# Kernel optimization log

Measured on AMD Instinct MI355X. Metric: run time of the kernel, lower is better.

## Reference

```python
"""One inference step (1 layer) of a hybrid streaming encoder: parallel mLSTM + RG-LRU branches
merged by per-channel sigmoid gates (Griffin-style), each branch widened with a SiLU gate path,
pre-RMSNorm with adaLN shift/scale/gate from a per-sequence conditioning vector, final RMSNorm.

Inputs:
  x_prompt (BATCH, SEQ, D_MODEL)            first SEQ frames of BATCH new streams (positions 0..SEQ-1)
  x_sample (DEC_BATCH, DEC_SEQ, D_MODEL)    next frames of DEC_BATCH running streams (positions PAST_LEN..)
  c_prompt (BATCH, D_MODEL), c_sample (DEC_BATCH, D_MODEL)   conditioning vectors
  state_C    (DEPTH, DEC_BATCH, H_A, DH_A, DH_A)  mLSTM matrix memory (stabilised, layout [v, k])
  state_n    (DEPTH, DEC_BATCH, H_A, DH_A)        mLSTM normaliser
  state_m    (DEPTH, DEC_BATCH, H_A)              mLSTM running-max stabiliser
  state_h    (DEPTH, DEC_BATCH, D_B)              RG-LRU hidden state
  state_conv (DEPTH, DEC_BATCH, CONV_W-1, D_B)    last CONV_W-1 inputs of the RG-LRU causal conv (oldest first)
  then the weights (leading DEPTH axis, except g_final).
Output tuple:
  (y_prompt (BATCH,SEQ,D_MODEL), y_sample (DEC_BATCH,DEC_SEQ,D_MODEL),
   C_p (DEPTH,BATCH,H_A,DH_A,DH_A), n_p (DEPTH,BATCH,H_A,DH_A), m_p (DEPTH,BATCH,H_A),
   h_p (DEPTH,BATCH,D_B), conv_p (DEPTH,BATCH,CONV_W-1,D_B),
   C_s, n_s, m_s, h_s, conv_s  (same layouts with DEC_BATCH))
"""
import jax, jax.numpy as jnp
from jax import lax
import numpy as np

D_MODEL = 1024
BATCH = 16
SEQ = 2048
DEPTH = 1
DEC_BATCH = 8
DEC_SEQ = 16
PAST_LEN = 2048

CHUNK = 64
D_A = 1024
H_A = 4
DH_A = D_A // H_A
D_B = 1024
NB_B = 8
BS_B = D_B // NB_B
CONV_W = 4
LRU_C = 8.0
EPS = 1e-6
SPLITS = [D_A, D_A, D_A, D_A, D_A, H_A, H_A, D_B, D_B]
D_IN = sum(SPLITS)


def _rmsnorm(x, g):
    xf = x.astype(jnp.float32)
    y = xf * lax.rsqrt(jnp.mean(xf * xf, axis=-1, keepdims=True) + EPS)
    return (y * g.astype(jnp.float32)).astype(x.dtype)


def _mlstm_block(state, inp):
    C, n, m = state
    q, k, v, ig, lf = inp
    L = q.shape[2]
    b = jnp.cumsum(lf, axis=-1)
    causal = jnp.tril(jnp.ones((L, L), dtype=bool))
    logw = b[..., :, None] - b[..., None, :] + ig[..., None, :]
    logw = jnp.where(causal, logw, -jnp.inf)
    m_inter = b + m[..., None]
    m_t = jnp.maximum(m_inter, jnp.max(logw, axis=-1))
    w = jnp.exp(logw - m_t[..., None])
    s_inter = jnp.exp(m_inter - m_t)
    wqk = w * jnp.einsum('bhqd,bhsd->bhqs', q, k)
    num = s_inter[..., None] * jnp.einsum('bhvk,bhqk->bhqv', C, q) + jnp.einsum('bhqs,bhsv->bhqv', wqk, v)
    den = s_inter * jnp.einsum('bhk,bhqk->bhq', n, q) + jnp.sum(wqk, axis=-1)
    h = num / jnp.maximum(jnp.abs(den), jnp.exp(-m_t))[..., None]
    m_end = m_t[..., -1]
    decay_prev = jnp.exp(b[..., -1] + m - m_end)
    ws = jnp.exp(b[..., -1:] - b + ig - m_end[..., None])
    C_new = decay_prev[..., None, None] * C + jnp.einsum('bhs,bhsv,bhsk->bhvk', ws, v, k)
    n_new = decay_prev[..., None] * n + jnp.einsum('bhs,bhsk->bhk', ws, k)
    return (C_new, n_new, m_end), h


def _mlstm(q, k, v, ig, lf, state, chunk):
    B, L = q.shape[0], q.shape[1]
    nc = L // chunk

    def to_blocks(t):
        t = t.reshape((B, nc, chunk) + t.shape[2:])
        return jnp.moveaxis(jnp.moveaxis(t, 1, 0), 3, 2)

    xs = (to_blocks(q), to_blocks(k), to_blocks(v), to_blocks(ig), to_blocks(lf))
    state_out, h = lax.scan(_mlstm_block, state, xs)
    h = jnp.transpose(h, (1, 0, 3, 2, 4)).reshape(B, L, H_A, DH_A)
    return h, state_out


def _rglru(xb, conv_buf, h0, conv_w, conv_b, w_ra, b_ra, w_rx, b_rx, lam, start_pos):
    B, L = xb.shape[0], xb.shape[1]
    xpad = jnp.concatenate([conv_buf.astype(xb.dtype), xb], axis=1)
    xc = conv_b + xpad[:, 0:L] * conv_w[0]
    for j in range(1, CONV_W):
        xc = xc + xpad[:, j:j + L] * conv_w[j]
    new_buf = xpad[:, -(CONV_W - 1):]
    xc = xc.astype(jnp.float32)
    blk = xc.reshape(B, L, NB_B, BS_B)
    r = jax.nn.sigmoid(jnp.einsum('blni,nij->blnj', blk, w_ra.astype(jnp.float32)).reshape(B, L, D_B) + b_ra)
    i = jax.nn.sigmoid(jnp.einsum('blni,nij->blnj', blk, w_rx.astype(jnp.float32)).reshape(B, L, D_B) + b_rx)
    log_a = -LRU_C * r * jax.nn.softplus(-lam.astype(jnp.float32))
    a = jnp.exp(log_a)
    mult = jnp.sqrt(-jnp.expm1(2.0 * log_a))
    pos = jnp.arange(L) + start_pos
    mult = jnp.where((pos == 0)[None, :, None], 1.0, mult)
    bt = mult * i * xc
    bt = bt.at[:, 0].add(a[:, 0] * h0.astype(jnp.float32))

    def combine(e1, e2):
        a1, b1 = e1
        a2, b2 = e2
        return a1 * a2, a2 * b1 + b2

    _, h = lax.associative_scan(combine, (a, bt), axis=1)
    return h, h[:, -1], new_buf


def _layer(x, c, st, lw, start_pos, chunk):
    (w_mod, b_mod, g_norm, w_in, b_if, g_head, conv_w, conv_b, w_ra, b_ra, w_rx, b_rx, lam,
     w_gate, b_gate, w_out_a, w_out_b, w_o) = lw
    C0, n0, m0, h0, buf0 = st
    B, L = x.shape[0], x.shape[1]
    mod = c @ w_mod + b_mod
    shift, scale, gate = mod[:, :D_MODEL], mod[:, D_MODEL:2 * D_MODEL], mod[:, 2 * D_MODEL:]
    u = _rmsnorm(x, g_norm) * (1.0 + scale[:, None]) + shift[:, None]
    proj = u @ w_in
    idx = [int(s) for s in np.cumsum(SPLITS)[:-1]]
    q, k, v, o, z_a, ig, fg, xb, z_b = jnp.split(proj, idx, axis=-1)
    f32 = jnp.float32
    qh = q.astype(f32).reshape(B, L, H_A, DH_A)
    kh = k.astype(f32).reshape(B, L, H_A, DH_A) * (DH_A ** -0.5)
    vh = v.astype(f32).reshape(B, L, H_A, DH_A)
    ig = ig.astype(f32) + b_if[:H_A].astype(f32)
    lf = jax.nn.log_sigmoid(fg.astype(f32) + b_if[H_A:].astype(f32))
    h_a, (C1, n1, m1) = _mlstm(qh, kh, vh, ig, lf, (C0.astype(f32), n0.astype(f32), m0.astype(f32)), chunk)
    h_a = h_a * lax.rsqrt(jnp.mean(h_a * h_a, axis=-1, keepdims=True) + EPS)
    h_a = h_a.reshape(B, L, D_A) * g_head.astype(f32)
    y_a = (jax.nn.silu(z_a.astype(f32)) * jax.nn.sigmoid(o.astype(f32)) * h_a).astype(x.dtype)
    h_b, h1, buf1 = _rglru(xb, buf0, h0, conv_w, conv_b, w_ra, b_ra, w_rx, b_rx, lam, start_pos)
    y_b = (jax.nn.silu(z_b.astype(f32)) * h_b).astype(x.dtype)
    g = jax.nn.sigmoid(u @ w_gate + b_gate)
    merged = g[..., :D_MODEL] * (y_a @ w_out_a) + g[..., D_MODEL:] * (y_b @ w_out_b)
    y = x + gate[:, None] * (merged @ w_o)
    return y, (C1, n1, m1, h1.astype(x.dtype), buf1)


def setup_inputs(seed: int = 0) -> dict:
    key = jax.random.key(seed)
    ks = jax.random.split(key, 32)
    nrm = jax.random.normal
    D = D_MODEL
    u_lam = jax.random.uniform(ks[20], (DEPTH, D_B), minval=0.9, maxval=0.999)
    a_base = u_lam ** (1.0 / LRU_C)
    lam = jnp.log(a_base) - jnp.log1p(-a_base)
    b_if = jnp.concatenate([-1.0 + 0.1 * nrm(ks[21], (DEPTH, H_A)),
                            3.0 + 0.5 * nrm(ks[22], (DEPTH, H_A))], axis=-1)
    return {
        "x_prompt": nrm(ks[0], (BATCH, SEQ, D)),
        "x_sample": nrm(ks[1], (DEC_BATCH, DEC_SEQ, D)),
        "c_prompt": nrm(ks[2], (BATCH, D)),
        "c_sample": nrm(ks[3], (DEC_BATCH, D)),
        "state_C": 0.1 * nrm(ks[4], (DEPTH, DEC_BATCH, H_A, DH_A, DH_A)),
        "state_n": 0.1 * nrm(ks[5], (DEPTH, DEC_BATCH, H_A, DH_A)),
        "state_m": nrm(ks[6], (DEPTH, DEC_BATCH, H_A)),
        "state_h": 0.5 * nrm(ks[7], (DEPTH, DEC_BATCH, D_B)),
        "state_conv": nrm(ks[8], (DEPTH, DEC_BATCH, CONV_W - 1, D_B)),
        "w_mod": 0.5 * D ** -0.5 * nrm(ks[9], (DEPTH, D, 3 * D)),
        "b_mod": 0.01 * nrm(ks[10], (DEPTH, 3 * D)),
        "g_norm": 1.0 + 0.01 * nrm(ks[11], (DEPTH, D)),
        "w_in": D ** -0.5 * nrm(ks[12], (DEPTH, D, D_IN)),
        "b_if": b_if,
        "g_head": 1.0 + 0.01 * nrm(ks[13], (DEPTH, D_A)),
        "conv_w": CONV_W ** -0.5 * nrm(ks[14], (DEPTH, CONV_W, D_B)),
        "conv_b": 0.01 * nrm(ks[15], (DEPTH, D_B)),
        "w_ra": BS_B ** -0.5 * nrm(ks[16], (DEPTH, NB_B, BS_B, BS_B)),
        "b_ra": 0.01 * nrm(ks[17], (DEPTH, D_B)),
        "w_rx": BS_B ** -0.5 * nrm(ks[18], (DEPTH, NB_B, BS_B, BS_B)),
        "b_rx": 0.01 * nrm(ks[19], (DEPTH, D_B)),
        "lam": lam,
        "w_gate": D ** -0.5 * nrm(ks[23], (DEPTH, D, 2 * D)),
        "b_gate": 0.01 * nrm(ks[24], (DEPTH, 2 * D)),
        "w_out_a": D_A ** -0.5 * nrm(ks[25], (DEPTH, D_A, D)),
        "w_out_b": D_B ** -0.5 * nrm(ks[26], (DEPTH, D_B, D)),
        "w_o": D ** -0.5 * nrm(ks[27], (DEPTH, D, D)),
        "g_final": 1.0 + 0.01 * nrm(ks[28], (D,)),
    }


def reference(x_prompt, x_sample, c_prompt, c_sample, state_C, state_n, state_m, state_h, state_conv,
              w_mod, b_mod, g_norm, w_in, b_if, g_head, conv_w, conv_b, w_ra, b_ra, w_rx, b_rx, lam,
              w_gate, b_gate, w_out_a, w_out_b, w_o, g_final):
    f32 = jnp.float32
    Bp = x_prompt.shape[0]
    zero_state = (jnp.zeros((Bp, H_A, DH_A, DH_A), f32), jnp.zeros((Bp, H_A, DH_A), f32),
                  jnp.zeros((Bp, H_A), f32), jnp.zeros((Bp, D_B), x_prompt.dtype),
                  jnp.zeros((Bp, CONV_W - 1, D_B), x_prompt.dtype))
    xp, xs = x_prompt, x_sample
    new_p = [[], [], [], [], []]
    new_s = [[], [], [], [], []]
    for l in range(DEPTH):
        lw = (w_mod[l], b_mod[l], g_norm[l], w_in[l], b_if[l], g_head[l], conv_w[l], conv_b[l],
              w_ra[l], b_ra[l], w_rx[l], b_rx[l], lam[l], w_gate[l], b_gate[l],
              w_out_a[l], w_out_b[l], w_o[l])
        xp, sp = _layer(xp, c_prompt, zero_state, lw, 0, CHUNK)
        xs, ss = _layer(xs, c_sample, (state_C[l], state_n[l], state_m[l], state_h[l], state_conv[l]),
                        lw, PAST_LEN, x_sample.shape[1])
        for j in range(5):
            new_p[j].append(sp[j])
            new_s[j].append(ss[j])
    y_prompt = _rmsnorm(xp, g_final)
    y_sample = _rmsnorm(xs, g_final)
    C_p, n_p, m_p, h_p, conv_p = [jnp.stack(t, axis=0) for t in new_p]
    C_s, n_s, m_s, h_s, conv_s = [jnp.stack(t, axis=0) for t in new_s]
    return (y_prompt, y_sample, C_p, n_p, m_p, h_p, conv_p, C_s, n_s, m_s, h_s, conv_s)
```

## Files before the change

kernel.hip:

```cpp
#include <hip/hip_runtime.h>
#include <hip/hip_cooperative_groups.h>
#include <cstdio>
#include <cstdint>
namespace cg = cooperative_groups;

#ifndef GEMM_DRAIN
#define GEMM_DRAIN 0
#endif
#ifndef SYNC_PROBE
#define SYNC_PROBE 0
#endif
#ifndef MK_ONE_LAUNCH
#define MK_ONE_LAUNCH 1
#endif

#define LAS __attribute__((address_space(3)))
typedef unsigned short bf16_t;
typedef short bf16x8 __attribute__((ext_vector_type(8)));
typedef short s16x4 __attribute__((ext_vector_type(4)));
typedef float f32x4 __attribute__((ext_vector_type(4)));
typedef unsigned u32x4 __attribute__((ext_vector_type(4)));
typedef unsigned u32x2 __attribute__((ext_vector_type(2)));

constexpr int DM = 1024, NTP = 32768, NTS = 128, NTT = NTP + NTS, SEQ = 2048, DSEQ = 16;
// ... 167 lines not shown
#define XB_XSUB(j)  (1280 + 64 * (j))
#define XB_XGEN(j)  (2304 + 64 * (j))
#define XB_TOP      3328
#define XB_TOPGEN   3392
#define XCD_BAR_WORDS 3456
#define XB_SPIN_CAP (1u << 18)

__device__ __forceinline__ unsigned xb_ld(unsigned* p)              { return __hip_atomic_load(p, __ATOMIC_RELAXED, __HIP_MEMORY_SCOPE_AGENT); }
__device__ __forceinline__ unsigned xb_add(unsigned* p, unsigned v) { return __hip_atomic_fetch_add(p, v, __ATOMIC_RELAXED, __HIP_MEMORY_SCOPE_AGENT); }
__device__ __forceinline__ unsigned xb_xcc_id() { return (unsigned)__builtin_amdgcn_s_getreg((3 << 11) | 20) & 0xFu; }
#define XB_SPIN(cond, bar) do { unsigned _sp = 0; while (cond) { __builtin_amdgcn_s_sleep(1); \
    if ((++_sp & 255u) == 0u) { if (xb_ld(&(bar)[XB_TMO])) break; if (_sp > XB_SPIN_CAP) { atomicAdd(&(bar)[XB_TMO], 1u); break; } } } } while (0)

struct XcdBarrier {
    unsigned* bar; unsigned x;
    volatile LAS unsigned* st;
};

__device__ __forceinline__ XcdBarrier xcd_barrier_post(unsigned* bar, volatile LAS unsigned* st) {
    XcdBarrier b; b.bar = bar; b.x = xb_xcc_id(); b.st = st;
    if (threadIdx.x == 0) (void)xb_add(&bar[XB_XCNT(b.x)], 1u);
    return b;
}
__device__ __forceinline__ void xcd_barrier_complete(unsigned* bar, unsigned x, unsigned& nloc, unsigned& nx) {
    const unsigned G = gridDim.x * gridDim.y * gridDim.z;
    unsigned sum, cnt, mine, sp = 0u;
    for (;;) {
        sum = 0u; cnt = 0u; mine = 0u;
#pragma unroll
        for (unsigned j = 0; j < 16; ++j) { const unsigned c = xb_ld(&bar[XB_XCNT(j)]); sum += c; cnt += (c > 0u) ? 1u : 0u; mine = (j == x) ? c : mine; }
        if (sum == G) break;
        __builtin_amdgcn_s_sleep(1);
        if ((++sp & 255u) == 0u) { if (xb_ld(&bar[XB_TMO])) break; if (sp > XB_SPIN_CAP) { atomicAdd(&bar[XB_TMO], 1u); break; } }
    }
    nloc = mine > 0u ? mine : 1u; nx = cnt > 0u ? cnt : 1u;
}

__device__ __forceinline__ void xcd_barrier(const XcdBarrier& b) {
    asm volatile("s_waitcnt vmcnt(0)" ::: "memory");
    __syncthreads();
    if (threadIdx.x == 0) {
        unsigned* bar = b.bar;
        __builtin_amdgcn_s_waitcnt(0);
        unsigned nloc = b.st[0], nx = b.st[1];
        if (nloc == 0u) { xcd_barrier_complete(bar, b.x, nloc, nx); b.st[0] = nloc; b.st[1] = nx; }
        const unsigned old = xb_add(&bar[XB_XSUB(b.x)], 1u);
        const unsigned gen = old / nloc;
        if (old + 1u == (gen + 1u) * nloc) {
            __builtin_amdgcn_fence(__ATOMIC_RELEASE, "agent");
            asm volatile("s_waitcnt vmcnt(0)" ::: "memory");
            const unsigned og = xb_add(&bar[XB_TOP], 1u);
            const unsigned tg = og / nx;
            if (og + 1u == (tg + 1u) * nx) xb_add(&bar[XB_TOPGEN], 1u);
            else XB_SPIN(xb_ld(&bar[XB_TOPGEN]) == tg, bar);
            __builtin_amdgcn_fence(__ATOMIC_ACQUIRE, "agent");
            xb_add(&bar[XB_XGEN(b.x)], 1u);
            asm volatile("s_waitcnt vmcnt(0)" ::: "memory");
        } else {
            XB_SPIN(xb_ld(&bar[XB_XGEN(b.x)]) == gen, bar);
            __builtin_amdgcn_fence(__ATOMIC_ACQUIRE, "agent");
            asm volatile("s_waitcnt vmcnt(0)" ::: "memory");
        }
    }
    __syncthreads();
}


struct TV { bf16_t* big; bf16_t* sm; };
__device__ __forceinline__ bf16_t* tv_tile(const TV& t, int pm) { return pm < 128 ? t.big + (size_t)pm * 256 * DM : t.sm; }
__device__ __forceinline__ bf16_t* tv_row(const TV& t, int row) { return row < NTP ? t.big + (size_t)row * DM : t.sm + (size_t)(row - NTP) * DM; }

struct Epi1 {
    static constexpr bool PERM = true;
    __device__ __forceinline__ void mid(f32x4 (&)[2][2][4][2], const pg8::Unit&, int, int, int, LAS unsigned char*) const {}
    TV Q, K, V, OG, XB, SZB, GA, GB; const float* b_gate;
    __device__ __forceinline__ void operator()(f32x4 (&acc)[2][2][4][2], const pg8::Unit& u, int wr, int wc, int fr, int fq, LAS unsigned char* lds) const {
        const int pn = u.pn; int type, colt; TV tv; const float* bias = nullptr;
        if (pn < 4) { type = 0; tv = Q; colt = pn * 256; }
        else if (pn < 8) { type = 1; tv = K; colt = (pn - 4) * 256; }
        else if (pn < 12) { type = 0; tv = V; colt = (pn - 8) * 256; }
        else if (pn < 20) { type = 2; tv = OG; colt = (pn - 12) * 128; }
        else if (pn < 24) { type = 0; tv = XB; colt = (pn - 20) * 256; }
        else if (pn < 28) { type = 3; tv = SZB; colt = (pn - 24) * 256; }
        else if (pn < 32) { type = 4; tv = GA; colt = (pn - 28) * 256; bias = b_gate + colt; }
        else { type = 4; tv = GB; colt = (pn - 32) * 256; bias = b_gate + 1024 + colt; }
        bf16_t* base = tv_tile(tv, u.pm);
        const int nai = (u.pm < 128) ? 2 : 1;
        const int cl = wc * 32 + 8 * fq;
        if (type == 2) {
#pragma unroll
            for (int ai = 0; ai < 2; ++ai) if (ai < nai)
#pragma unroll
                for (int m = 0; m < 4; ++m) {
                    bf16_t* rowp = base + (size_t)(ai * 128 + wr * 64 + m * 16 + fr) * DM + colt + cl;
                    float v[8];
#pragma unroll
                    for (int n = 0; n < 2; ++n)
#pragma unroll
                        for (int j = 0; j < 4; ++j) { const float o = acc[ai][0][m][n][j], z = acc[ai][1][m][n][j]; v[n * 4 + j] = sigm(o) * z * sigm(z); }
                    u32x4 w; w.x = pg8::cvt_pk_bf16(v[0], v[1]); w.y = pg8::cvt_pk_bf16(v[2], v[3]); w.z = pg8::cvt_pk_bf16(v[4], v[5]); w.w = pg8::cvt_pk_bf16(v[6], v[7]);
                    *(u32x4*)rowp = w;
                }
        } else if (type == 4) {
            f32x4 bv[2][2];
#pragma unroll
            for (int bj = 0; bj < 2; ++bj)
#pragma unroll
                for (int n = 0; n < 2; ++n) bv[bj][n] = *(const f32x4*)(bias + bj * 128 + cl + 4 * n);
#pragma unroll
            for (int ai = 0; ai < 2; ++ai) if (ai < nai)
#pragma unroll
                for (int m = 0; m < 4; ++m) {
                    bf16_t* rowp = base + (size_t)(ai * 128 + wr * 64 + m * 16 + fr) * DM + colt + cl;
#pragma unroll
                    for (int bj = 0; bj < 2; ++bj) {
                        float v[8];
#pragma unroll
                        for (int n = 0; n < 2; ++n)
#pragma unroll
                            for (int j = 0; j < 4; ++j) v[n * 4 + j] = sigm(acc[ai][bj][m][n][j] + bv[bj][n][j]);
                        u32x4 w; w.x = pg8::cvt_pk_bf16(v[0], v[1]); w.y = pg8::cvt_pk_bf16(v[2], v[3]); w.z = pg8::cvt_pk_bf16(v[4], v[5]); w.w = pg8::cvt_pk_bf16(v[6], v[7]);
                        *(u32x4*)(rowp + bj * 128) = w;
                    }
                }
        } else {
            const float sc = (type == 1) ? 0.0625f : 1.0f; const bool silu = (type == 3);
#pragma unroll
            for (int ai = 0; ai < 2; ++ai) if (ai < nai)
#pragma unroll
                for (int m = 0; m < 4; ++m) {
                    bf16_t* rowp = base + (size_t)(ai * 128 + wr * 64 + m * 16 + fr) * DM + colt + cl;
#pragma unroll
                    for (int bj = 0; bj < 2; ++bj) {
                        float v[8];
#pragma unroll
                        for (int n = 0; n < 2; ++n)
#pragma unroll
                            for (int j = 0; j < 4; ++j) { float x = acc[ai][bj][m][n][j] * sc; if (silu) x = x * sigm(x); v[n * 4 + j] = x; }
                        u32x4 w; w.x = pg8::cvt_pk_bf16(v[0], v[1]); w.y = pg8::cvt_pk_bf16(v[2], v[3]); w.z = pg8::cvt_pk_bf16(v[4], v[5]); w.w = pg8::cvt_pk_bf16(v[6], v[7]);
                        *(u32x4*)(rowp + bj * 128) = w;
                    }
                }
        }
        ACC_ZERO(acc);
    }
};
struct Prob1 { TV U; const bf16_t* W;
    __device__ __forceinline__ const char* a(const pg8::Unit& u) const { return (const char*)tv_tile(U, u.pm); }
    __device__ __forceinline__ const char* b(const pg8::Unit& u) const { return (const char*)(W + (size_t)u.pn * 256 * DM); } };

struct Epi2 {
    static constexpr bool PERM = true;
    __device__ __forceinline__ void mid(f32x4 (&acc)[2][2][4][2], const pg8::Unit& u, int t, int wr, int fr, LAS unsigned char* lds) const {
        if (u.sub != 0 || t == 0 || (t & 3) != 0) return;
        const int hd = t >> 2;
        const LAS float* RS = (const LAS float*)(lds + RS_OFF) + u.slot * 1024;
#pragma unroll
        for (int ai = 0; ai < 2; ++ai)
#pragma unroll
            for (int m = 0; m < 4; ++m) { const int rl = ai * 128 + wr * 64 + m * 16 + fr;
                const float ratio = RS[rl * 4 + hd - 1] * __builtin_amdgcn_rcpf(RS[rl * 4 + hd]);
#pragma unroll
                for (int bj = 0; bj < 2; ++bj)
#pragma unroll
                    for (int n = 0; n < 2; ++n) acc[ai][bj][m][n] = acc[ai][bj][m][n] * ratio; }
    }
    TV GA, GB, MG;
    __device__ __forceinline__ void operator()(f32x4 (&acc)[2][2][4][2], const pg8::Unit& u, int wr, int wc, int fr, int fq, LAS unsigned char* lds) const {
        const bf16_t* ga = tv_tile(GA, u.pm); const bf16_t* gb = tv_tile(GB, u.pm); bf16_t* mg = tv_tile(MG, u.pm);
        {
            int t_ = threadIdx.x; asm volatile("" : "+v"(t_));
            const unsigned off0 = (unsigned)(((t_ >> 6) * 32 + (t_ & 63) / 4) << 11) + (unsigned)((t_ & 3) << 7);
            const char* gbt = (const char*)(gb + u.pn * 256); const char* gat = (const char*)(ga + u.pn * 256);
#pragma unroll
            for (int q = 0; q < 2; ++q) { __builtin_amdgcn_global_load_lds((const unsigned*)(gbt + off0 + q * 32768u), (LAS unsigned*)(lds + PF_OFF), 16, 0, 0);
                if (u.sub == 0) __builtin_amdgcn_global_load_lds((const unsigned*)(gat + off0 + q * 32768u), (LAS unsigned*)(lds + PF_OFF), 16, 0, 0); }
        }
        const int nai = (u.pm < 128) ? 2 : 1;
        const int col0 = u.pn * 256 + wc * 32 + 8 * fq;
#pragma unroll
        for (int ai = 0; ai < 2; ++ai) if (ai < nai)
#pragma unroll
            for (int m = 0; m < 4; ++m) {
                const size_t ro = (size_t)(ai * 128 + wr * 64 + m * 16 + fr) * DM + col0;
                const float rs3 = ((const LAS float*)(lds + RS_OFF))[u.slot * 1024 + (ai * 128 + wr * 64 + m * 16 + fr) * 4 + 3];
#pragma unroll
                for (int bj = 0; bj < 2; ++bj) {
                    const u32x4 gbw = *(const u32x4*)(gb + ro + bj * 128);
                    float gbv[8] = {bflo(gbw.x), bfhi(gbw.x), bflo(gbw.y), bfhi(gbw.y), bflo(gbw.z), bfhi(gbw.z), bflo(gbw.w), bfhi(gbw.w)};
                    if (u.sub == 0) {
                        const u32x4 gaw = *(const u32x4*)(ga + ro + bj * 128);
                        float gav[8] = {bflo(gaw.x), bfhi(gaw.x), bflo(gaw.y), bfhi(gaw.y), bflo(gaw.z), bfhi(gaw.z), bflo(gaw.w), bfhi(gaw.w)};
#pragma unroll
                        for (int n = 0; n < 2; ++n)
#pragma unroll
                            for (int j = 0; j < 4; ++j) acc[ai][bj][m][n][j] *= rs3 * gav[n * 4 + j] * __builtin_amdgcn_rcpf(fmaxf(gbv[n * 4 + j], 1e-30f));
                    } else {
                        float v[8];
#pragma unroll
                        for (int n = 0; n < 2; ++n)
#pragma unroll
                            for (int j = 0; j < 4; ++j) v[n * 4 + j] = acc[ai][bj][m][n][j] * fmaxf(gbv[n * 4 + j], 1e-30f);
                        u32x4 w; w.x = pg8::cvt_pk_bf16(v[0], v[1]); w.y = pg8::cvt_pk_bf16(v[2], v[3]); w.z = pg8::cvt_pk_bf16(v[4], v[5]); w.w = pg8::cvt_pk_bf16(v[6], v[7]);
                        *(u32x4*)(mg + ro + bj * 128) = w;
                    }
                }
            }
        if (u.sub == 1) ACC_ZERO(acc);
    }
};
struct Prob2 { TV YA, YB; const bf16_t* WA; const bf16_t* WB;
    __device__ __forceinline__ const char* a(const pg8::Unit& u) const { return (const char*)tv_tile(u.sub ? YB : YA, u.pm); }
    __device__ __forceinline__ const char* b(const pg8::Unit& u) const { return (const char*)((u.sub ? WB : WA) + (size_t)u.pn * 256 * DM); } };

struct Epi3 {
    static constexpr bool PERM = true;
    __device__ __forceinline__ void mid(f32x4 (&)[2][2][4][2], const pg8::Unit&, int, int, int, LAS unsigned char*) const {}
    const float* xp; bf16_t* yb; const float* modg; float* rowss;
    __device__ __forceinline__ void operator()(f32x4 (&acc)[2][2][4][2], const pg8::Unit& u, int wr, int wc, int fr, int fq, LAS unsigned char* lds) const {
        const int col0 = u.pn * 256 + wc * 32 + 8 * fq;
        const float* xb = xp + (size_t)u.pm * 256 * DM;
        int t_ = threadIdx.x; asm volatile("" : "+v"(t_));
        const int rl_ = (t_ >> 8) * 64 + (t_ & 15);
        {
            const char* xt = (const char*)(xb + u.pn * 256);
            const unsigned off0 = (unsigned)(((t_ >> 6) * 32 + (t_ & 63) / 8) << 12) + (unsigned)((t_ & 7) << 7);
#pragma unroll
            for (int q = 0; q < 4; ++q) __builtin_amdgcn_global_load_lds((const unsigned*)(xt + off0 + q * 32768u), (LAS unsigned*)(lds + PF_OFF), 16, 0, 0);
        }
        bf16_t* ob = yb + (size_t)u.pm * 256 * DM;
        const float* gp = modg + (u.pm >> 3) * DM + col0;
#pragma unroll
        for (int ai = 0; ai < 2; ++ai)
#pragma unroll
            for (int m = 0; m < 4; ++m) {
                const int rl = ai * 128 + wr * 64 + m * 16 + fr;
                const size_t ro = (size_t)rl * DM + col0;
                float ss = 0.f;
#pragma unroll
                for (int bj = 0; bj < 2; ++bj) {
                    const f32x4 y0 = *(const f32x4*)(xb + ro + bj * 128) + *(const f32x4*)(gp + bj * 128) * acc[ai][bj][m][0];
                    const f32x4 y1 = *(const f32x4*)(xb + ro + bj * 128 + 4) + *(const f32x4*)(gp + bj * 128 + 4) * acc[ai][bj][m][1];
                    ss += ((y0[0] * y0[0] + y0[1] * y0[1]) + (y0[2] * y0[2] + y0[3] * y0[3])) + ((y1[0] * y1[0] + y1[1] * y1[1]) + (y1[2] * y1[2] + y1[3] * y1[3]));
                    u32x4 w; w.x = pk2(y0[0], y0[1]); w.y = pk2(y0[2], y0[3]); w.z = pk2(y1[0], y1[1]); w.w = pk2(y1[2], y1[3]);
                    *(u32x4*)(ob + ro + bj * 128) = w;
                }
                ss += __shfl_xor(ss, 16); ss += __shfl_xor(ss, 32);
                if (fq == 0) rowss[((size_t)u.pm * 256 + ai * 128 + m * 16 + rl_) * 16 + u.pn * 4 + (t_ >> 6 & 3)] = ss;
            }
        ACC_ZERO(acc);
    }
};
struct Prob3 { TV MG; const bf16_t* WO;
    __device__ __forceinline__ const char* a(const pg8::Unit& u) const { return (const char*)tv_tile(MG, u.pm); }
    __device__ __forceinline__ const char* b(const pg8::Unit& u) const { return (const char*)(WO + (size_t)u.pn * 256 * DM); } };


__device__ __forceinline__ void mini_gemm2(const Params& p, LAS unsigned char* lds) {
    const int lane = threadIdx.x & 63, wave = threadIdx.x >> 6, g = lane >> 4, li = lane & 15, tsel = wave >> 2, ksl = wave & 3;
    unsigned char* ws = p.ws;
    const bf16_t* ya = (const bf16_t*)(ws + WS_SMALL + SM_V * SMALL_B); const bf16_t* yb = (const bf16_t*)(ws + WS_SMALL + SM_SZB * SMALL_B);
    const bf16_t* ga = (const bf16_t*)(ws + WS_SMALL + SM_GA * SMALL_B); const bf16_t* gb = (const bf16_t*)(ws + WS_SMALL + SM_GB * SMALL_B);
    bf16_t* mg = (bf16_t*)(ws + WS_SMALL + SM_U * SMALL_B);
    const bf16_t* wa = (const bf16_t*)(ws + WS_WAT); const bf16_t* wb = (const bf16_t*)(ws + WS_WBT);
    LAS float* red = (LAS float*)lds;
    for (int t0 = blockIdx.x * 2; t0 < 512; t0 += gridDim.x * 2) {
        const int wt = t0 + tsel, r0 = (wt >> 6) * 16, c0 = (wt & 63) * 16;
        const bf16_t* pa = ya + (size_t)(r0 + li) * DM + ksl * 256 + 8 * g; const bf16_t* pb = yb + (size_t)(r0 + li) * DM + ksl * 256 + 8 * g;
        const bf16_t* qa = wa + (size_t)(c0 + li) * DM + ksl * 256 + 8 * g; const bf16_t* qb = wb + (size_t)(c0 + li) * DM + ksl * 256 + 8 * g;
        f32x4 a1 = (f32x4){0.f, 0.f, 0.f, 0.f}, a2 = (f32x4){0.f, 0.f, 0.f, 0.f};
#pragma unroll
        for (int k0 = 0; k0 < 256; k0 += 32) {
            a1 = __builtin_amdgcn_mfma_f32_16x16x32_bf16(*(const bf16x8*)(pa + k0), *(const bf16x8*)(qa + k0), a1, 0, 0, 0);
            a2 = __builtin_amdgcn_mfma_f32_16x16x32_bf16(*(const bf16x8*)(pb + k0), *(const bf16x8*)(qb + k0), a2, 0, 0, 0);
        }
        { const float* hss = (const float*)(ws + WS_HSS);
#pragma unroll
          for (int r = 0; r < 4; ++r) { const f32x4 hs = *(const f32x4*)(hss + (size_t)(NTP + r0 + 4 * g + r) * 16 + ksl * 4);
              a1[r] *= rsqrtf(((hs[0] + hs[1]) + (hs[2] + hs[3])) * (1.0f / 256.0f) + EPS); } }
        *(LAS f32x4*)(red + (wave * 64 + lane) * 8) = a1; *(LAS f32x4*)(red + (wave * 64 + lane) * 8 + 4) = a2;
        __syncthreads();
        if (ksl == 0) {
#pragma unroll
            for (int q = 1; q < 4; ++q) { a1 += *(const LAS f32x4*)(red + ((wave + q) * 64 + lane) * 8); a2 += *(const LAS f32x4*)(red + ((wave + q) * 64 + lane) * 8 + 4); }
#pragma unroll
            for (int r = 0; r < 4; ++r) { const size_t o = (size_t)(r0 + 4 * g + r) * DM + c0 + li;
                mg[o] = (bf16_t)f2bf(bf2f(ga[o]) * a1[r] + bf2f(gb[o]) * a2[r]); }
        }
        __syncthreads();
    }
}
__device__ __forceinline__ void mini_gemm3(const Params& p, LAS unsigned char* lds) {
    const int lane = threadIdx.x & 63, wave = threadIdx.x >> 6, g = lane >> 4, li = lane & 15, tsel = wave >> 2, ksl = wave & 3;
    unsigned char* ws = p.ws;
    const bf16_t* mg = (const bf16_t*)(ws + WS_SMALL + SM_U * SMALL_B); const bf16_t* wo = (const bf16_t*)(ws + WS_WOT);
    const float* modg = (const float*)(ws + WS_MODG);
    LAS float* red = (LAS float*)lds;
    for (int t0 = blockIdx.x * 2; t0 < 512; t0 += gridDim.x * 2) {
        const int wt = t0 + tsel, r0 = (wt >> 6) * 16, c0 = (wt & 63) * 16;
        const bf16_t* pa = mg + (size_t)(r0 + li) * DM + ksl * 256 + 8 * g; const bf16_t* qa = wo + (size_t)(c0 + li) * DM + ksl * 256 + 8 * g;
        f32x4 a1 = (f32x4){0.f, 0.f, 0.f, 0.f};
#pragma unroll
        for (int k0 = 0; k0 < 256; k0 += 32) a1 = __builtin_amdgcn_mfma_f32_16x16x32_bf16(*(const bf16x8*)(pa + k0), *(const bf16x8*)(qa + k0), a1, 0, 0, 0);
        *(LAS f32x4*)(red + (wave * 64 + lane) * 4) = a1;
        __syncthreads();
        if (ksl == 0) {
#pragma unroll
            for (int q = 1; q < 4; ++q) a1 += *(const LAS f32x4*)(red + ((wave + q) * 64 + lane) * 4);
#pragma unroll
            for (int r = 0; r < 4; ++r) { const int row = r0 + 4 * g + r, col = c0 + li;
                p.out[O_YS + (size_t)row * DM + col] = p.in[1][(size_t)row * DM + col] + modg[(16 + (row >> 4)) * DM + col] * a1[r]; }
        }
        __syncthreads();
    }
}

__device__ __forceinline__ void transpose_item(const float* W, int ldw, int col0, int k0, bf16_t* WT, int ldt, int row0, LAS float* scr, int lane, const float* kscale = nullptr) {
#pragma unroll
    for (int i = 0; i < 32; ++i) { const int kk = 2 * i + (lane >> 5); float v = W[(size_t)(k0 + kk) * ldw + col0 + (lane & 31)]; if (kscale) v *= kscale[k0 + kk]; scr[kk * 33 + (lane & 31)] = v; }
    LDS_WAIT(); asm volatile("" ::: "memory");
    const int c = lane & 7;
#pragma unroll
    for (int j = 0; j < 4; ++j) { const int n = (lane >> 3) + 8 * j; const LAS float* s = scr + (8 * c) * 33 + n;
        u32x4 o; o.x = pk2(s[0 * 33], s[1 * 33]); o.y = pk2(s[2 * 33], s[3 * 33]); o.z = pk2(s[4 * 33], s[5 * 33]); o.w = pk2(s[6 * 33], s[7 * 33]);
        *(u32x4*)(WT + (size_t)(row0 + n) * ldt + k0 + 8 * c) = o; }
    LDS_WAIT(); asm volatile("" ::: "memory");
}

__device__ __forceinline__ void phase0(const Params& p, LAS unsigned char* lds) {
    const int tid = threadIdx.x, lane = tid & 63, wave = tid >> 6, G = gridDim.x;
    unsigned char* ws = p.ws;
    for (int it = blockIdx.x; it < 192; it += G) {
        const int cgp = it % 48, ks = it / 48;
        LAS float* cs = (LAS float*)lds;
        LAS float* red = (LAS float*)(lds + 24576);
        for (int i = tid; i < 24 * 256; i += 512) { const int b = i >> 8, k = i & 255; cs[k * 24 + b] = (b < 16) ? p.in[2][b * DM + ks * 256 + k] : p.in[3][(b - 16) * DM + ks * 256 + k]; }
        __syncthreads();
        const int col = tid & 63, kq = tid >> 6;
        float a[24];
#pragma unroll
        for (int b = 0; b < 24; ++b) a[b] = 0.f;
        const float* wm = p.in[9] + (size_t)(ks * 256 + kq * 32) * 3072 + cgp * 64 + col;
        for (int kk = 0; kk < 32; ++kk) { const float w = wm[(size_t)kk * 3072];
#pragma unroll
            for (int b = 0; b < 24; ++b) a[b] += cs[(kq * 32 + kk) * 24 + b] * w; }
#pragma unroll
        for (int b = 0; b < 24; ++b) red[(kq * 24 + b) * 64 + col] = a[b];
        __syncthreads();
        float* modp = (float*)(ws + WS_MODP);
        for (int i = tid; i < 24 * 64; i += 512) { const int b = i >> 6, c = i & 63; float s = 0.f;
#pragma unroll
            for (int q = 0; q < 8; ++q) s += red[(q * 24 + b) * 64 + c];
            modp[((size_t)ks * 24 + b) * 3072 + cgp * 64 + c] = s; }
        __syncthreads();
    }
    { float* wif = (float*)(ws + WS_WIF);
      for (int i = blockIdx.x * 512 + tid; i < 8 * DM; i += G * 512) { const int g = i >> 10, k = i & 1023; wif[i] = p.in[12][(size_t)k * DIN + 5120 + g]; } }
}

__device__ __forceinline__ void weight_items(const Params& p, LAS float* scr, int lane, int wave, int G) {
    unsigned char* ws = p.ws;
    const int gw = blockIdx.x * 8 + wave, NGW = G * 8;
    constexpr int I_W1 = 288 * 16, I_SQ = 32 * 16, I_R = 64, NIT = I_W1 + 3 * I_SQ + 2 * I_R;
    for (int it = gw; it < NIT; it += NGW) {
        int r = it;
        if (r < I_W1) {
            const int rg = r >> 4, kb = r & 15, pn = rg >> 3, c0 = (rg & 7) * 32; const float* W; int ldw, col;
            if (pn < 12) { W = p.in[12]; ldw = DIN; col = rg * 32; }
            else if (pn < 20) { W = p.in[12]; ldw = DIN; const int j = pn - 12; col = (c0 < 128) ? 3072 + 128 * j + c0 : 4096 + 128 * j + (c0 - 128); }
            else if (pn < 24) { W = p.in[12]; ldw = DIN; col = 5128 + (rg * 32 - 5120); }
            else if (pn < 28) { W = p.in[12]; ldw = DIN; col = 6152 + (rg * 32 - 6144); }
            else { W = p.in[22]; ldw = 2048; col = rg * 32 - 7168; }
            transpose_item(W, ldw, col, kb * 64, (bf16_t*)(ws + WS_W1T), DM, rg * 32, scr, lane); continue; }
        r -= I_W1;
        if (r < 3 * I_SQ) { const int w = r / I_SQ, q = r % I_SQ, rg = q >> 4, kb = q & 15;
            transpose_item(p.in[24 + w], DM, rg * 32, kb * 64, (bf16_t*)(ws + (w == 0 ? WS_WAT : (w == 1 ? WS_WBT : WS_WOT))), DM, rg * 32, scr, lane, w == 0 ? p.in[14] : nullptr); continue; }
        r -= 3 * I_SQ;
        { const int w = r / I_R, q = r % I_R, n = q >> 3, rg = (q >> 1) & 3, kb = q & 1;
          transpose_item(p.in[w ? 19 : 17] + (size_t)n * 16384, 128, rg * 32, kb * 64, (bf16_t*)(ws + (w ? WS_WRXT : WS_WRAT)) + (size_t)n * 16384, 128, rg * 32, scr, lane); }
    }
}

__device__ __forceinline__ void phase1(const Params& p, LAS unsigned char* lds) {
    const int tid = threadIdx.x, lane = tid & 63, wave = tid >> 6, G = gridDim.x;
    unsigned char* ws = p.ws;
    LAS float* wif = (LAS float*)lds;
    { const float* src = (const float*)(ws + WS_WIF); for (int i = tid; i < 8 * DM; i += 512) wif[i] = src[i]; }
    __syncthreads();
    const float* modp = (const float*)(ws + WS_MODP); const float* b_mod = p.in[10]; const float* g_norm = p.in[11]; const float* b_if = p.in[13];
    float* IF = (float*)(ws + WS_IF);
    TV U{(bf16_t*)(ws + WS_U), (bf16_t*)(ws + WS_SMALL + SM_U * SMALL_B)};
    { float* modg = (float*)(ws + WS_MODG);
      for (int i = blockIdx.x * 512 + tid; i < 24 * DM; i += G * 512) { const int b = i >> 10, c = i & 1023; float s = b_mod[2048 + c];
#pragma unroll
          for (int ks = 0; ks < 4; ++ks) s += modp[((size_t)ks * 24 + b) * 3072 + 2048 + c];
          modg[i] = s; } }
    const bool h32 = (lane & 32) != 0, h16 = (lane & 16) != 0, h8 = (lane & 8) != 0;
    const int gi = (h32 ? 4 : 0) + (h16 ? 2 : 0) + (h8 ? 1 : 0);
    const float bif = b_if[gi];
    if (wave >= 4) weight_items(p, (LAS float*)(lds + 32768 + wave * 8448), lane, wave, G);
    for (int wi = blockIdx.x * 8 + wave; wi < NTP / 16 + NTS; wi += G * 8) {
        const int row0 = wi < NTP / 16 ? wi * 16 : NTP + (wi - NTP / 16), nrow = wi < NTP / 16 ? 16 : 1;
        const int bidx = row0 < NTP ? (row0 >> 11) : 16 + ((row0 - NTP) >> 4);
        f32x4 sc[4], sh[4];
#pragma unroll
        for (int j = 0; j < 4; ++j) { const int idx = 4 * lane + 256 * j;
            f32x4 s = *(const f32x4*)(b_mod + idx), c = *(const f32x4*)(b_mod + 1024 + idx);
#pragma unroll
            for (int ks = 0; ks < 4; ++ks) { const float* mp = modp + ((size_t)ks * 24 + bidx) * 3072; s += *(const f32x4*)(mp + idx); c += *(const f32x4*)(mp + 1024 + idx); }
            sh[j] = s; sc[j] = *(const f32x4*)(g_norm + idx) * (c + 1.0f); }
        const float* xbase = row0 < NTP ? p.in[0] + (size_t)row0 * DM : p.in[1] + (size_t)(row0 - NTP) * DM;
        f32x4 nv[4];
#pragma unroll
        for (int j = 0; j < 4; ++j) nv[j] = *(const f32x4*)(xbase + 4 * lane + 256 * j);
        for (int r = 0; r < nrow; ++r) {
            const int row = row0 + r;
            f32x4 v[4]; float ss = 0.f;
#pragma unroll
            for (int j = 0; j < 4; ++j) { v[j] = nv[j]; ss += (v[j][0] * v[j][0] + v[j][1] * v[j][1]) + (v[j][2] * v[j][2] + v[j][3] * v[j][3]); }
            if (r + 1 < nrow) {
#pragma unroll
                for (int j = 0; j < 4; ++j) nv[j] = *(const f32x4*)(xbase + (size_t)(r + 1) * DM + 4 * lane + 256 * j); }
            const float rs = rsqrtf(wave_sum(ss) * (1.0f / DM) + EPS);
            bf16_t* ur = tv_row(U, row);
            float d[8];
#pragma unroll
            for (int g = 0; g < 8; ++g) d[g] = 0.f;
#pragma unroll
            for (int j = 0; j < 4; ++j) { v[j] = v[j] * rs * sc[j] + sh[j];
                u32x2 w; w.x = pk2(v[j][0], v[j][1]); w.y = pk2(v[j][2], v[j][3]); *(u32x2*)(ur + 4 * lane + 256 * j) = w;
#pragma unroll
                for (int g = 0; g < 8; ++g) { const f32x4 wv = *(const LAS f32x4*)(wif + g * DM + 4 * lane + 256 * j); d[g] += (v[j][0] * wv[0] + v[j][1] * wv[1]) + (v[j][2] * wv[2] + v[j][3] * wv[3]); } }
            float e[4], f[2], gs;
#pragma unroll
            for (int i = 0; i < 4; ++i) { const float send = h32 ? d[i] : d[i + 4], keep = h32 ? d[i + 4] : d[i]; e[i] = keep + __shfl_xor(send, 32); }
#pragma unroll
            for (int i = 0; i < 2; ++i) { const float send = h16 ? e[i] : e[i + 2], keep = h16 ? e[i + 2] : e[i]; f[i] = keep + __shfl_xor(send, 16); }
            { const float send = h8 ? f[0] : f[1], keep = h8 ? f[1] : f[0]; gs = keep + __shfl_xor(send, 8); }
            gs += __shfl_xor(gs, 4); gs += __shfl_xor(gs, 2); gs += __shfl_xor(gs, 1);
            if ((lane & 7) == 0) { float x = gs + bif;
                if (gi >= 4) x = fminf(x, 0.f) - __logf(1.0f + __expf(-fabsf(x)));
                IF[(size_t)row * 8 + gi] = x; }
        }
    }
    if (wave < 4) weight_items(p, (LAS float*)(lds + 32768 + wave * 8448), lane, wave, G);
}

constexpr int ML_QS = 0, ML_KS = 33792, ML_CB = 67584, ML_VS = 109824, ML_VW = 119040, ML_HS = 128256, ML_F = 137472;
__device__ __forceinline__ void mlstm_item(const Params& p, LAS unsigned char* lds, int b, int h, int vs, bool smp, bool dry) {
    int tid_ = threadIdx.x; asm volatile("" : "+v"(tid_));
    const int tid = tid_, lane = tid & 63, w = __builtin_amdgcn_readfirstlane(tid >> 6), g = lane >> 4, li = lane & 15, q4 = li >> 2, p4 = li & 3;
    unsigned char* ws = p.ws;
    const int L = smp ? DSEQ : 64, nch = smp ? 1 : SEQ / 64;
    const int row0 = smp ? NTP + b * DSEQ : b * SEQ;
    const bf16_t* qb = (smp ? (const bf16_t*)(ws + WS_SMALL + SM_Q * SMALL_B) + (size_t)(b * DSEQ) * DM : (const bf16_t*)(p.out) + (size_t)row0 * DM) + h * 256;
    const bf16_t* kb = (smp ? (const bf16_t*)(ws + WS_SMALL + SM_K * SMALL_B) + (size_t)(b * DSEQ) * DM : (const bf16_t*)((unsigned char*)p.out + 64 * MiB) + (size_t)row0 * DM) + h * 256;
    bf16_t* vb = (smp ? (bf16_t*)(ws + WS_SMALL + SM_V * SMALL_B) + (size_t)(b * DSEQ) * DM : (bf16_t*)(ws + WS_V) + (size_t)row0 * DM) + h * 256 + vs * 64;
    const float* IFb = (const float*)(ws + WS_IF) + (size_t)row0 * 8;
    float* HSSb = (float*)(ws + WS_HSS) + (size_t)row0 * 16 + h * 4 + vs;
    const bf16_t* ogb = (smp ? (const bf16_t*)(ws + WS_SMALL + SM_OG * SMALL_B) + (size_t)(b * DSEQ) * DM : (const bf16_t*)(ws + WS_OG) + (size_t)row0 * DM) + h * 256 + vs * 64;
    LAS float* F = (LAS float*)(lds + ML_F);
    LAS float *IG = F, *LF = F + 64, *HSQ = F + 128;
    LAS float *GGw = F + 264 + 320 * w, *MMw = GGw + 64, *SIw = GGw + 128, *EMw = GGw + 192, *WSw = GGw + 256;
    const int bh = b * 4 + h;
    const int vt = w & 3, ktb = (w >> 2) * 8, i0 = 2 * (w & 3);
    f32x4 cst[8], nst[2];
    float m_state;
    if (smp) {
        const float* C0 = p.in[4] + (size_t)bh * 65536 + (size_t)(vs * 64 + vt * 16 + li) * 256;
#pragma unroll
        for (int i = 0; i < 8; ++i) cst[i] = *(const f32x4*)(C0 + (ktb + i) * 16 + 4 * g);
#pragma unroll
        for (int q = 0; q < 2; ++q) nst[q] = (li == 0) ? *(const f32x4*)(p.in[5] + bh * 256 + (ktb + i0 + q) * 16 + 4 * g) : (f32x4){0.f, 0.f, 0.f, 0.f};
        m_state = p.in[6][bh];
    } else {
#pragma unroll
        for (int i = 0; i < 8; ++i) cst[i] = (f32x4){0.f, 0.f, 0.f, 0.f};
        nst[0] = (f32x4){0.f, 0.f, 0.f, 0.f}; nst[1] = nst[0];
        m_state = 0.f;
    }
#pragma unroll
    for (int i = 0; i < 8; ++i) { u32x2 wv; wv.x = pk2(cst[i][0], cst[i][1]); wv.y = pk2(cst[i][2], cst[i][3]);
        *(LAS u32x2*)(lds + ML_CB + (vt * 16 + li) * 528 + ((ktb + i) * 16 + 4 * g) * 2) = wv; }
    if (li == 0) {
#pragma unroll
        for (int q = 0; q < 2; ++q) { u32x2 wv; wv.x = pk2(nst[q][0], nst[q][1]); wv.y = pk2(nst[q][2], nst[q][3]);
            *(LAS u32x2*)(lds + ML_CB + 64 * 528 + ((ktb + i0 + q) * 16 + 4 * g) * 2) = wv; } }
    u32x4 rq[4], rk[4], rv; float rig = 0.f, rlf = 0.f;
    const u32x4 z4 = (u32x4){0u, 0u, 0u, 0u};
#define ML_PREFETCH(c) do { const int t0_ = (c) * 64; \
        _Pragma("unroll") for (int i_ = 0; i_ < 4; ++i_) { const int id_ = tid + 512 * i_, r_ = id_ >> 5, ch_ = id_ & 31; \
            if (!smp || r_ < L) { rq[i_] = *(const u32x4*)(qb + (size_t)(t0_ + r_) * DM + ch_ * 8); rk[i_] = *(const u32x4*)(kb + (size_t)(t0_ + r_) * DM + ch_ * 8); } else { rq[i_] = z4; rk[i_] = z4; } } \
        { const int r_ = tid >> 3, ch_ = tid & 7; rv = (!smp || r_ < L) ? *(const u32x4*)(vb + (size_t)(t0_ + r_) * DM + ch_ * 8) : z4; } \
        if (tid < 64) { if (!smp || tid < L) { rig = IFb[(size_t)(t0_ + tid) * 8 + h]; rlf = IFb[(size_t)(t0_ + tid) * 8 + 4 + h]; } else { rig = -INFINITY; rlf = 0.f; } } } while (0)
    ML_PREFETCH(0);
    bf16x8 ones; { const short o1 = (short)0x3F80;
#pragma unroll
        for (int j = 0; j < 8; ++j) ones[j] = o1; }
    const int tt = w >> 1, hb = (w & 1) * 2;
    for (int c = 0; c < nch; ++c) {
        const int t0 = c * 64;
#pragma unroll
        for (int i = 0; i < 4; ++i) { const int id = tid + 512 * i, r = id >> 5, ch = id & 31;
            *(LAS u32x4*)(lds + ML_QS + r * 528 + ch * 16) = rq[i]; *(LAS u32x4*)(lds + ML_KS + r * 528 + ch * 16) = rk[i]; }
        const u32x4 vcur = rv;
        { const int r = tid >> 3, ch = tid & 7; *(LAS u32x4*)(lds + ML_VS + r * 144 + ch * 16) = vcur; }
        if (tid < 64) { IG[tid] = rig; LF[tid] = rlf; }
        BAR_LDS();
        if (c + 1 < nch) ML_PREFETCH(c + 1);
        float decay, m_next;
        {
            const float bc = wave_scan_add(LF[lane]);
            const float gs = IG[lane] - bc;
            const float cm = wave_scan_max(gs);
            const float Mt = fmaxf(m_state, cm);
            const float ML_ = __builtin_bit_cast(float, __builtin_amdgcn_readlane(__builtin_bit_cast(int, Mt), 63));
            const float bL = __builtin_bit_cast(float, __builtin_amdgcn_readlane(__builtin_bit_cast(int, bc), 63));
            GGw[lane] = gs; MMw[lane] = Mt; SIw[lane] = __expf(m_state - Mt); EMw[lane] = __expf(-(bc + Mt)); WSw[lane] = __expf(gs - ML_);
            decay = __expf(m_state - ML_); m_next = bL + ML_;
        }
        { const int r = tid >> 3, ch = tid & 7; const float wsr = WSw[r];
          u32x4 o; o.x = pk2(bflo(vcur.x) * wsr, bfhi(vcur.x) * wsr); o.y = pk2(bflo(vcur.y) * wsr, bfhi(vcur.y) * wsr); o.z = pk2(bflo(vcur.z) * wsr, bfhi(vcur.z) * wsr); o.w = pk2(bflo(vcur.w) * wsr, bfhi(vcur.w) * wsr);
          *(LAS u32x4*)(lds + ML_VW + r * 144 + ch * 16) = o; }
        {
            bf16x8 qf[8];
#pragma unroll
            for (int kk = 0; kk < 8; ++kk) qf[kk] = *(const LAS bf16x8*)(lds + ML_QS + (tt * 16 + li) * 528 + (kk * 32 + g * 8) * 2);
            const float mt = MMw[tt * 16 + li];
// ... 385 lines not shown
```

Measured before the change: 1.346 ms.

## Store gate-ratio and gate-B in fused GEMM epilogue, drop divisions in merge

The gate GEMM epilogue now computes both sigmoid gates of a column pair together. It stores GA as sigma(a)/sigma(b), computed as (1+e^-b)/(1+e^-a), and GB as sigma(b), which lets the merge epilogue and the fallback path drop the reciprocal and clamp and load only one gate tensor per sub-unit. The weight transpose interleaves the gate-A and gate-B columns to fit this pairing. The transpose work moves from split wave-level calls inside the norm pass into the preceding setup function, so the schedule overlap changes. The ratio form risks bf16 precision loss when sigma(a)/sigma(b) is large, and there is an exp clamp at -30.

```diff
diff --git a/kernel.hip b/kernel.hip
--- a/kernel.hip
+++ b/kernel.hip
@@ -273,8 +273,7 @@
         else if (pn < 20) { type = 2; tv = OG; colt = (pn - 12) * 128; }
         else if (pn < 24) { type = 0; tv = XB; colt = (pn - 20) * 256; }
         else if (pn < 28) { type = 3; tv = SZB; colt = (pn - 24) * 256; }
-        else if (pn < 32) { type = 4; tv = GA; colt = (pn - 28) * 256; bias = b_gate + colt; }
-        else { type = 4; tv = GB; colt = (pn - 32) * 256; bias = b_gate + 1024 + colt; }
+        else { type = 4; tv = GA; colt = (pn - 28) * 128; bias = b_gate + colt; }
         bf16_t* base = tv_tile(tv, u.pm);
         const int nai = (u.pm < 128) ? 2 : 1;
         const int cl = wc * 32 + 8 * fq;
@@ -297,22 +296,23 @@
 #pragma unroll
             for (int bj = 0; bj < 2; ++bj)
 #pragma unroll
-                for (int n = 0; n < 2; ++n) bv[bj][n] = *(const f32x4*)(bias + bj * 128 + cl + 4 * n);
+                for (int n = 0; n < 2; ++n) bv[bj][n] = *(const f32x4*)(bias + bj * 1024 + cl + 4 * n);
+            bf16_t* baseb = tv_tile(GB, u.pm);
 #pragma unroll
             for (int ai = 0; ai < 2; ++ai) if (ai < nai)
 #pragma unroll
                 for (int m = 0; m < 4; ++m) {
-                    bf16_t* rowp = base + (size_t)(ai * 128 + wr * 64 + m * 16 + fr) * DM + colt + cl;
-#pragma unroll
-                    for (int bj = 0; bj < 2; ++bj) {
-                        float v[8];
-#pragma unroll
-                        for (int n = 0; n < 2; ++n)
-#pragma unroll
-                            for (int j = 0; j < 4; ++j) v[n * 4 + j] = sigm(acc[ai][bj][m][n][j] + bv[bj][n][j]);
-                        u32x4 w; w.x = pg8::cvt_pk_bf16(v[0], v[1]); w.y = pg8::cvt_pk_bf16(v[2], v[3]); w.z = pg8::cvt_pk_bf16(v[4], v[5]); w.w = pg8::cvt_pk_bf16(v[6], v[7]);
-                        *(u32x4*)(rowp + bj * 128) = w;
-                    }
+                    const size_t ro = (size_t)(ai * 128 + wr * 64 + m * 16 + fr) * DM + colt + cl;
+                    float vr[8], vg[8];
+#pragma unroll
+                    for (int n = 0; n < 2; ++n)
+#pragma unroll
+                        for (int j = 0; j < 4; ++j) { const float ea = __expf(-(acc[ai][0][m][n][j] + bv[0][n][j])), eb = __expf(-fmaxf(acc[ai][1][m][n][j] + bv[1][n][j], -30.f));
+                            vg[n * 4 + j] = __builtin_amdgcn_rcpf(1.0f + eb); vr[n * 4 + j] = (1.0f + eb) * __builtin_amdgcn_rcpf(1.0f + ea); }
+                    u32x4 w; w.x = pg8::cvt_pk_bf16(vr[0], vr[1]); w.y = pg8::cvt_pk_bf16(vr[2], vr[3]); w.z = pg8::cvt_pk_bf16(vr[4], vr[5]); w.w = pg8::cvt_pk_bf16(vr[6], vr[7]);
+                    *(u32x4*)(base + ro) = w;
+                    w.x = pg8::cvt_pk_bf16(vg[0], vg[1]); w.y = pg8::cvt_pk_bf16(vg[2], vg[3]); w.z = pg8::cvt_pk_bf16(vg[4], vg[5]); w.w = pg8::cvt_pk_bf16(vg[6], vg[7]);
+                    *(u32x4*)(baseb + ro) = w;
                 }
         } else {
             const float sc = (type == 1) ? 0.0625f : 1.0f; const bool silu = (type == 3);
@@ -364,8 +364,7 @@
             const unsigned off0 = (unsigned)(((t_ >> 6) * 32 + (t_ & 63) / 4) << 11) + (unsigned)((t_ & 3) << 7);
             const char* gbt = (const char*)(gb + u.pn * 256); const char* gat = (const char*)(ga + u.pn * 256);
 #pragma unroll
-            for (int q = 0; q < 2; ++q) { __builtin_amdgcn_global_load_lds((const unsigned*)(gbt + off0 + q * 32768u), (LAS unsigned*)(lds + PF_OFF), 16, 0, 0);
-                if (u.sub == 0) __builtin_amdgcn_global_load_lds((const unsigned*)(gat + off0 + q * 32768u), (LAS unsigned*)(lds + PF_OFF), 16, 0, 0); }
+            for (int q = 0; q < 2; ++q) __builtin_amdgcn_global_load_lds((const unsigned*)((u.sub == 0 ? gat : gbt) + off0 + q * 32768u), (LAS unsigned*)(lds + PF_OFF), 16, 0, 0);
         }
         const int nai = (u.pm < 128) ? 2 : 1;
         const int col0 = u.pn * 256 + wc * 32 + 8 * fq;
@@ -377,21 +376,19 @@
                 const float rs3 = ((const LAS float*)(lds + RS_OFF))[u.slot * 1024 + (ai * 128 + wr * 64 + m * 16 + fr) * 4 + 3];
 #pragma unroll
                 for (int bj = 0; bj < 2; ++bj) {
-                    const u32x4 gbw = *(const u32x4*)(gb + ro + bj * 128);
+                    const u32x4 gbw = *(const u32x4*)((u.sub == 0 ? ga : gb) + ro + bj * 128);
                     float gbv[8] = {bflo(gbw.x), bfhi(gbw.x), bflo(gbw.y), bfhi(gbw.y), bflo(gbw.z), bfhi(gbw.z), bflo(gbw.w), bfhi(gbw.w)};
                     if (u.sub == 0) {
-                        const u32x4 gaw = *(const u32x4*)(ga + ro + bj * 128);
-                        float gav[8] = {bflo(gaw.x), bfhi(gaw.x), bflo(gaw.y), bfhi(gaw.y), bflo(gaw.z), bfhi(gaw.z), bflo(gaw.w), bfhi(gaw.w)};
 #pragma unroll
                         for (int n = 0; n < 2; ++n)
 #pragma unroll
-                            for (int j = 0; j < 4; ++j) acc[ai][bj][m][n][j] *= rs3 * gav[n * 4 + j] * __builtin_amdgcn_rcpf(fmaxf(gbv[n * 4 + j], 1e-30f));
+                            for (int j = 0; j < 4; ++j) acc[ai][bj][m][n][j] *= rs3 * gbv[n * 4 + j];
                     } else {
                         float v[8];
 #pragma unroll
                         for (int n = 0; n < 2; ++n)
 #pragma unroll
-                            for (int j = 0; j < 4; ++j) v[n * 4 + j] = acc[ai][bj][m][n][j] * fmaxf(gbv[n * 4 + j], 1e-30f);
+                            for (int j = 0; j < 4; ++j) v[n * 4 + j] = acc[ai][bj][m][n][j] * gbv[n * 4 + j];
                         u32x4 w; w.x = pg8::cvt_pk_bf16(v[0], v[1]); w.y = pg8::cvt_pk_bf16(v[2], v[3]); w.z = pg8::cvt_pk_bf16(v[4], v[5]); w.w = pg8::cvt_pk_bf16(v[6], v[7]);
                         *(u32x4*)(mg + ro + bj * 128) = w;
                     }
@@ -476,7 +473,7 @@
             for (int q = 1; q < 4; ++q) { a1 += *(const LAS f32x4*)(red + ((wave + q) * 64 + lane) * 8); a2 += *(const LAS f32x4*)(red + ((wave + q) * 64 + lane) * 8 + 4); }
 #pragma unroll
             for (int r = 0; r < 4; ++r) { const size_t o = (size_t)(r0 + 4 * g + r) * DM + c0 + li;
-                mg[o] = (bf16_t)f2bf(bf2f(ga[o]) * a1[r] + bf2f(gb[o]) * a2[r]); }
+                mg[o] = (bf16_t)f2bf(bf2f(gb[o]) * (bf2f(ga[o]) * a1[r] + a2[r])); }
         }
         __syncthreads();
     }
@@ -547,10 +544,7 @@
     }
     { float* wif = (float*)(ws + WS_WIF);
       for (int i = blockIdx.x * 512 + tid; i < 8 * DM; i += G * 512) { const int g = i >> 10, k = i & 1023; wif[i] = p.in[12][(size_t)k * DIN + 5120 + g]; } }
-}
-
-__device__ __forceinline__ void weight_items(const Params& p, LAS float* scr, int lane, int wave, int G) {
-    unsigned char* ws = p.ws;
+    LAS float* scr = (LAS float*)(lds + wave * 16384);
     const int gw = blockIdx.x * 8 + wave, NGW = G * 8;
     constexpr int I_W1 = 288 * 16, I_SQ = 32 * 16, I_R = 64, NIT = I_W1 + 3 * I_SQ + 2 * I_R;
     for (int it = gw; it < NIT; it += NGW) {
@@ -561,7 +555,7 @@
             else if (pn < 20) { W = p.in[12]; ldw = DIN; const int j = pn - 12; col = (c0 < 128) ? 3072 + 128 * j + c0 : 4096 + 128 * j + (c0 - 128); }
             else if (pn < 24) { W = p.in[12]; ldw = DIN; col = 5128 + (rg * 32 - 5120); }
             else if (pn < 28) { W = p.in[12]; ldw = DIN; col = 6152 + (rg * 32 - 6144); }
-            else { W = p.in[22]; ldw = 2048; col = rg * 32 - 7168; }
+            else { W = p.in[22]; ldw = 2048; const int j = pn - 28; col = (c0 < 128) ? 128 * j + c0 : 1024 + 128 * j + (c0 - 128); }
             transpose_item(W, ldw, col, kb * 64, (bf16_t*)(ws + WS_W1T), DM, rg * 32, scr, lane); continue; }
         r -= I_W1;
         if (r < 3 * I_SQ) { const int w = r / I_SQ, q = r % I_SQ, rg = q >> 4, kb = q & 15;
@@ -589,7 +583,6 @@
     const bool h32 = (lane & 32) != 0, h16 = (lane & 16) != 0, h8 = (lane & 8) != 0;
     const int gi = (h32 ? 4 : 0) + (h16 ? 2 : 0) + (h8 ? 1 : 0);
     const float bif = b_if[gi];
-    if (wave >= 4) weight_items(p, (LAS float*)(lds + 32768 + wave * 8448), lane, wave, G);
     for (int wi = blockIdx.x * 8 + wave; wi < NTP / 16 + NTS; wi += G * 8) {
         const int row0 = wi < NTP / 16 ? wi * 16 : NTP + (wi - NTP / 16), nrow = wi < NTP / 16 ? 16 : 1;
         const int bidx = row0 < NTP ? (row0 >> 11) : 16 + ((row0 - NTP) >> 4);
@@ -634,7 +627,6 @@
                 IF[(size_t)row * 8 + gi] = x; }
         }
     }
-    if (wave < 4) weight_items(p, (LAS float*)(lds + 32768 + wave * 8448), lane, wave, G);
 }
 
 constexpr int ML_QS = 0, ML_KS = 33792, ML_CB = 67584, ML_VS = 109824, ML_VW = 119040, ML_HS = 128256, ML_F = 137472;
```

After: 1.329 ms. No clear change (-1.2%).
